# Performance work log

Hardware: AMD Instinct MI355X
Metric: run time of the kernel (lower is better)

The kernel has to match this reference:

```python
"""Hybrid decoder trunk: DEPTH layers, each = pre-RMSNorm -> one combined input projection -> three parallel
head groups (stick-breaking attention | Mamba-2 SSD | HGRN2) reading the same normalised input -> concatenation
over head groups -> one output projection (residual), then pre-RMSNorm squared-ReLU MLP (residual).
16 learned meta tokens are prepended before layer 0 and dropped at the end.

Inputs: x (BATCH, SEQ, D_MODEL) float32; learned parameters, per-layer ones stacked on a leading DEPTH axis.
Output: (BATCH, SEQ, D_MODEL).
"""
import math
import jax
import jax.numpy as jnp
from jax import lax
import numpy as np

D_MODEL = 1024
BATCH = 8
SEQ = 4096
DEPTH = 2

N_META = 16
CHUNK = 128
PAD = CHUNK - N_META
HEAD_DIM = 64
SB_HEADS = 4
SB_W = SB_HEADS * HEAD_DIM
SSD_HEADS = 8
SSD_W = SSD_HEADS * HEAD_DIM
SSD_GROUPS = 2
SSD_STATE = 128
SSD_CONV = 4
SSD_CONV_DIM = SSD_W + 2 * SSD_GROUPS * SSD_STATE
HG_HEADS = 4
HG_DK = 64
HG_DV = 64
HG_W = HG_HEADS * HG_DV
D_MIX = SB_W + SSD_W + HG_W
D_FF = 4 * D_MODEL
EPS = 1e-6
TINY = 1e-30
IN_SIZES = (SB_W, SB_W, SB_W,
            SSD_W, SSD_W, SSD_GROUPS * SSD_STATE, SSD_GROUPS * SSD_STATE, SSD_HEADS,
            HG_HEADS * HG_DK, HG_HEADS * HG_DK, HG_W, HG_W)
D_IN = 3 * SB_W + 2 * SSD_W + 2 * SSD_GROUPS * SSD_STATE + SSD_HEADS + 2 * HG_HEADS * HG_DK + 2 * HG_W


def rmsnorm(x, w):
    xf = x.astype(jnp.float32)
    y = xf * lax.rsqrt(jnp.mean(xf * xf, axis=-1, keepdims=True) + EPS)
    return (y * w.astype(jnp.float32)).astype(x.dtype)


def causal_depthwise_conv(u, w, b):
    y = lax.conv_general_dilated(
        u, w[:, None, :].astype(u.dtype), window_strides=(1,), padding=[(w.shape[0] - 1, 0)],
        dimension_numbers=('NWC', 'WIO', 'NWC'), feature_group_count=u.shape[-1])
    return y + b.astype(u.dtype)


def to_chunks(t):
    b, l = t.shape[:2]
    return jnp.moveaxis(t.reshape((b, l // CHUNK, CHUNK) + t.shape[2:]), 1, 0)


def from_chunks(t):
    n, b = t.shape[:2]
    return jnp.moveaxis(t, 0, 1).reshape((b, n * CHUNK) + t.shape[3:])


def masked_decay(seg, mask):
    return jnp.where(mask, jnp.exp(jnp.where(mask, seg, 0.0)), 0.0)


def stick_breaking_attention(q, k, v, valid):
    L, dh = q.shape[2], q.shape[3]
    scale = dh ** -0.5
    pos = jnp.arange(L)
    outs = []
    for blk in range(L // CHUNK):
        start, end = blk * CHUNK, (blk + 1) * CHUNK
        z = jnp.einsum('bhqd,bhkd->bhqk', q[:, :, start:end], k[:, :, :end]).astype(jnp.float32) * scale
        mask = (pos[None, :end] < pos[start:end, None]) & valid[None, :end]
        log_keep = jnp.where(mask, jax.nn.log_sigmoid(-z), 0.0)
        csum = jnp.cumsum(log_keep, axis=-1)
        log_w = jax.nn.log_sigmoid(z) + (csum[..., -1:] - csum)
        w = jnp.where(mask, jnp.exp(jnp.where(mask, log_w, 0.0)), 0.0)
        outs.append(jnp.einsum('bhqk,bhkd->bhqd', w.astype(v.dtype), v[:, :, :end]))
    return jnp.concatenate(outs, axis=2)


def stick_breaking_group(q, k, v, q_norm, k_norm, out_norm, valid):
    bsz, L, _ = q.shape
    shp = (bsz, L, SB_HEADS, HEAD_DIM)
    qh = jnp.transpose(rmsnorm(q.reshape(shp), q_norm), (0, 2, 1, 3))
    kh = jnp.transpose(rmsnorm(k.reshape(shp), k_norm), (0, 2, 1, 3))
    vh = jnp.transpose(v.reshape(shp), (0, 2, 1, 3))
    o = jnp.transpose(stick_breaking_attention(qh, kh, vh, valid), (0, 2, 1, 3))
    return rmsnorm(o, out_norm).reshape(bsz, L, SB_W)


def ssd_chunked(xdt, a, bm, cm):
    bsz = xdt.shape[0]
    rep = SSD_HEADS // SSD_GROUPS
    causal = jnp.tril(jnp.ones((CHUNK, CHUNK), dtype=bool))

    def step(state, inp):
        a_c, x_c, b_c, c_c = inp
        acum = jnp.cumsum(a_c, axis=1)
        seg = acum[:, :, None, :] - acum[:, None, :, :]
        decay = masked_decay(seg, causal[None, :, :, None])
        cb = jnp.repeat(jnp.einsum('btgn,bsgn->btsg', c_c, b_c), rep, axis=-1)
        y_diag = jnp.einsum('btsh,bshp->bthp', cb * decay, x_c)
        c_h = jnp.repeat(c_c, rep, axis=2)
        b_h = jnp.repeat(b_c, rep, axis=2)
        y_off = jnp.einsum('bthn,bhpn->bthp', c_h, state) * jnp.exp(acum)[..., None]
        w_end = jnp.exp(acum[:, -1:, :] - acum)
        state = state * jnp.exp(acum[:, -1, :])[:, :, None, None] + jnp.einsum('bshn,bsh,bshp->bhpn', b_h, w_end, x_c)
        return state, y_diag + y_off

    state0 = jnp.zeros((bsz, SSD_HEADS, HEAD_DIM, SSD_STATE), jnp.float32)
    xs = tuple(to_chunks(t.astype(jnp.float32)) for t in (a, xdt, bm, cm))
    _, y = lax.scan(step, state0, xs)
    return from_chunks(y)


def ssd_group(z, xs, bm, cm, dt_raw, conv_w, conv_b, dt_bias, a_log, d_skip, norm_w, vmask):
    bsz, L, _ = xs.shape
    f32 = jnp.float32
    xbc = jax.nn.silu(causal_depthwise_conv(jnp.concatenate([xs, bm, cm], axis=-1) * vmask, conv_w, conv_b))
    xs, bm, cm = jnp.split(xbc, [SSD_W, SSD_W + SSD_GROUPS * SSD_STATE], axis=-1)
    dt = jax.nn.softplus(dt_raw.astype(f32) + dt_bias.astype(f32)) * vmask.astype(f32)
    a_neg = -jnp.exp(a_log.astype(f32))
    xh = xs.reshape(bsz, L, SSD_HEADS, HEAD_DIM).astype(f32)
    y = ssd_chunked(xh * dt[..., None], dt * a_neg,
                    bm.reshape(bsz, L, SSD_GROUPS, SSD_STATE), cm.reshape(bsz, L, SSD_GROUPS, SSD_STATE))
    y = y + xh * d_skip.astype(f32)[:, None]
    y = y.reshape(bsz, L, SSD_W) * jax.nn.silu(z.astype(f32))
    y = rmsnorm(y.reshape(bsz, L, SSD_GROUPS, SSD_W // SSD_GROUPS), norm_w)
    return y.reshape(bsz, L, SSD_W).astype(z.dtype)


def hgrn2_chunked(q, k, v, log_f):
    bsz = q.shape[0]
    causal = jnp.tril(jnp.ones((CHUNK, CHUNK), dtype=bool))

    def step(S, inp):
        q_c, k_c, v_c, g_c = inp
        gcum = jnp.cumsum(g_c, axis=1)
        seg = gcum[:, :, None] - gcum[:, None, :]
        decay = masked_decay(seg, causal[None, :, :, None, None])
        scores = jnp.einsum('bthk,btshk,bshk->btsh', q_c, decay, k_c)
        o_intra = jnp.einsum('btsh,bshv->bthv', scores, v_c)
        o_inter = jnp.einsum('bthk,bhkv->bthv', q_c * jnp.exp(gcum), S)
        k_end = k_c * jnp.exp(gcum[:, -1:] - gcum)
        S = S * jnp.exp(gcum[:, -1])[..., None] + jnp.einsum('bshk,bshv->bhkv', k_end, v_c)
        return S, o_intra + o_inter

    S0 = jnp.zeros((bsz, HG_HEADS, HG_DK, HG_DV), jnp.float32)
    _, o = lax.scan(step, S0, tuple(to_chunks(t) for t in (q, k, v, log_f)))
    return from_chunks(o)


def hgrn2_group(q, f_logit, i_in, g, lb, out_norm, valid):
    bsz, L, _ = q.shape
    f32 = jnp.float32
    fl = f_logit.astype(f32)
    keep = valid[None, :, None]
    f = lb + (1.0 - lb) * jax.nn.sigmoid(fl)
    log_f = jnp.where(keep, jnp.log(jnp.maximum(f, TINY)), 0.0)
    k = jnp.where(keep, (1.0 - lb) * jax.nn.sigmoid(-fl), 0.0)
    v = jnp.where(keep, i_in.astype(f32), 0.0)
    qf = jax.nn.silu(q.astype(f32))
    shp = (bsz, L, HG_HEADS, HG_DK)
    o = hgrn2_chunked(qf.reshape(shp), k.reshape(shp), v.reshape(bsz, L, HG_HEADS, HG_DV), log_f.reshape(shp))
    o = rmsnorm(o, out_norm) * jax.nn.silu(g.astype(f32)).reshape(bsz, L, HG_HEADS, HG_DV)
    return o.reshape(bsz, L, HG_W).astype(q.dtype)


def setup_inputs(seed: int = 0) -> dict:
    key = jax.random.key(seed)
    ks = jax.random.split(key, 19)
    f32 = jnp.float32

    def normal(k, shape, scale):
        return scale * jax.random.normal(k, shape, f32)

    def gain(k, shape):
        return 1.0 + 0.01 * jax.random.normal(k, shape, f32)

    dt_init = jnp.exp(jax.random.uniform(ks[10], (DEPTH, SSD_HEADS), f32,
                                         minval=math.log(1e-3), maxval=math.log(1e-1)))
    return {
        'x': normal(ks[0], (BATCH, SEQ, D_MODEL), 1.0),
        'meta_tokens': normal(ks[1], (N_META, D_MODEL), 1.0),
        'hg_lb_logits': normal(ks[2], (DEPTH, HG_HEADS * HG_DK), 0.5),
        'norm_mix_w': gain(ks[3], (DEPTH, D_MODEL)),
        'w_in': normal(ks[4], (DEPTH, D_MODEL, D_IN), D_MODEL ** -0.5),
        'sb_q_norm': gain(ks[5], (DEPTH, HEAD_DIM)),
        'sb_k_norm': gain(ks[6], (DEPTH, HEAD_DIM)),
        'sb_out_norm': gain(ks[7], (DEPTH, SB_HEADS, HEAD_DIM)),
        'ssd_conv_w': normal(ks[8], (DEPTH, SSD_CONV, SSD_CONV_DIM), SSD_CONV ** -0.5),
        'ssd_conv_b': normal(ks[9], (DEPTH, SSD_CONV_DIM), 0.01),
        'ssd_dt_bias': dt_init + jnp.log(-jnp.expm1(-dt_init)),
        'ssd_A_log': jnp.log(jax.random.uniform(ks[11], (DEPTH, SSD_HEADS), f32, minval=1.0, maxval=16.0)),
        'ssd_D': gain(ks[12], (DEPTH, SSD_HEADS)),
        'ssd_norm_w': gain(ks[13], (DEPTH, SSD_GROUPS, SSD_W // SSD_GROUPS)),
        'hg_out_norm': gain(ks[14], (DEPTH, HG_HEADS, HG_DV)),
        'w_out': normal(ks[15], (DEPTH, D_MIX, D_MODEL), D_MIX ** -0.5),
        'norm_mlp_w': gain(ks[16], (DEPTH, D_MODEL)),
        'w_up': normal(ks[17], (DEPTH, D_MODEL, D_FF), D_MODEL ** -0.5),
        'w_down': normal(ks[18], (DEPTH, D_FF, D_MODEL), D_FF ** -0.5),
    }


def reference(x, meta_tokens, hg_lb_logits, norm_mix_w, w_in, sb_q_norm, sb_k_norm, sb_out_norm,
              ssd_conv_w, ssd_conv_b, ssd_dt_bias, ssd_A_log, ssd_D, ssd_norm_w, hg_out_norm,
              w_out, norm_mlp_w, w_up, w_down):
    bsz = x.shape[0]
    dtype = x.dtype
    lead = jnp.concatenate([jnp.zeros((PAD, D_MODEL), dtype), meta_tokens.astype(dtype)], axis=0)
    h = jnp.concatenate([jnp.broadcast_to(lead[None], (bsz, CHUNK, D_MODEL)), x], axis=1)
    L = h.shape[1]
    valid = jnp.arange(L) >= PAD
    vmask = valid[None, :, None].astype(dtype)
    probs = jax.nn.softmax(hg_lb_logits.astype(jnp.float32), axis=0)
    lbs = jnp.concatenate([jnp.zeros_like(probs[0:1]), jnp.cumsum(probs, axis=0)[:-1]], axis=0)
    split_at = np.cumsum(IN_SIZES)[:-1].tolist()
    for l in range(DEPTH):
        hn = rmsnorm(h, norm_mix_w[l])
        proj = hn @ w_in[l]
        (q_sb, k_sb, v_sb, z_ssd, x_ssd, b_ssd, c_ssd, dt_ssd,
         q_hg, f_hg, i_hg, g_hg) = jnp.split(proj, split_at, axis=-1)
        o_sb = stick_breaking_group(q_sb, k_sb, v_sb, sb_q_norm[l], sb_k_norm[l], sb_out_norm[l], valid)
        o_ssd = ssd_group(z_ssd, x_ssd, b_ssd, c_ssd, dt_ssd, ssd_conv_w[l], ssd_conv_b[l], ssd_dt_bias[l],
                          ssd_A_log[l], ssd_D[l], ssd_norm_w[l], vmask)
        o_hg = hgrn2_group(q_hg, f_hg, i_hg, g_hg, lbs[l], hg_out_norm[l], valid)
        h = h + jnp.concatenate([o_sb, o_ssd, o_hg], axis=-1) @ w_out[l]
        hn = rmsnorm(h, norm_mlp_w[l])
        h = h + jnp.square(jax.nn.relu(hn @ w_up[l])) @ w_down[l]
    return h[:, CHUNK:]
```

## Files before the change

kernel.hip:

```cpp
#include <hip/hip_runtime.h>
#include <hip/hip_cooperative_groups.h>
#include <cstdio>
#include <cstdint>
namespace cg = cooperative_groups;
namespace pg8 {
#define PG8_LAS __attribute__((address_space(3)))
typedef unsigned short bf16_t;
typedef short bf16x8 __attribute__((ext_vector_type(8)));
typedef float f32x4 __attribute__((ext_vector_type(4)));
typedef unsigned u32x4 __attribute__((ext_vector_type(4)));
constexpr int BM = 256, BK = 64, HALF = 128, HTB = HALF * BK * 2  , STAGE_BYTES = 8 * HTB, NXCD = 8, WGM = 8;

__host__ __device__ __forceinline__ int lds_byte(int r, int c) { const int st = (r >> 4) * 2 + (c >> 5), rr = r & 15, cc = c & 31, ob = rr * 64 + cc * 2; return st * 1024 + (ob ^ (((ob >> 9) & 1) << 5)); }
__host__ __device__ __forceinline__ void stage_rc(int b, int& R, int& C) { const int st = b / 1024, sb = b % 1024, swz = sb ^ (((sb >> 9) & 1) << 5); R = (st >> 1) * 16 + swz / 64; C = (st & 1) * 32 + (swz % 64) / 2; }
__host__ __device__ __forceinline__ int perm32(int rho) { const int n = rho >> 4, i = rho & 15; return 8 * (i >> 2) + 4 * n + (i & 3); }

struct Unit { int pm, pn; };
struct Gemm { const bf16_t* A; const bf16_t* Bt; int M, N, K; };

struct StaticOrder {
    int nM, nN, nwg, G, c;
    __host__ __device__ void init(int M, int N, int G_, int c_) { nM = M / BM; nN = N / BM; nwg = nM * nN; G = G_; c = c_; }
    __host__ __device__ bool next(int i, Unit& u) const {
        const long L = (long)i * G + c; if (L >= nwg) return false;
// ... 423 lines not shown
    { const size_t rowk = rowof(b, 32 * qblk + r); const bf16* kp = proj + rowk * LDP + C_KSB + hd * 64; const bf16* vp = proj + rowk * LDP + C_VSB + hd * 64;
#pragma unroll
      for (int kk = 0; kk < 4; ++kk) { kraw[kk] = *(const u32x4*)(kp + 16 * kk + 8 * h); vraw[kk] = *(const u32x4*)(vp + 16 * kk + 8 * h); } }
    { const int kt1 = qblk > 3 ? qblk - 1 : 3; const size_t rowk = rowof(b, 32 * kt1 + r); const bf16* kp = proj + rowk * LDP + C_KSB + hd * 64; const bf16* vp = proj + rowk * LDP + C_VSB + hd * 64;
#pragma unroll
      for (int kk = 0; kk < 4; ++kk) { kn1[kk] = *(const u32x4*)(kp + 16 * kk + 8 * h); vn1[kk] = *(const u32x4*)(vp + 16 * kk + 8 * h); } }
    bf16x8 qf[4];
    {
        const bf16* qp = proj + rowq * LDP + C_QSB + hd * 64;
        u32x4 raw[4]; float ss = 0.f; f32x4 gq[4][2], gk[4][2];
#pragma unroll
        for (int kk = 0; kk < 4; ++kk) { raw[kk] = *(const u32x4*)(qp + 16 * kk + 8 * h);
            gq[kk][0] = *(const f32x4*)(qn + 16 * kk + 8 * h); gq[kk][1] = *(const f32x4*)(qn + 16 * kk + 8 * h + 4); gk[kk][0] = *(const f32x4*)(kn + 16 * kk + 8 * h); gk[kk][1] = *(const f32x4*)(kn + 16 * kk + 8 * h + 4); }
#pragma unroll
        for (int kk = 0; kk < 4; ++kk)
#pragma unroll
            for (int e = 0; e < 4; ++e) { const float a = bflo(raw[kk][e]), c = bfhi(raw[kk][e]); ss += a * a + c * c; }
        ss += __shfl_xor(ss, 32);
        const float rs = __builtin_amdgcn_rsqf(ss * (1.f / 64.f) + EPS) * (0.125f * 1.4426950408889634f);
#pragma unroll
        for (int kk = 0; kk < 4; ++kk) { u32x4 p;
#pragma unroll
            for (int e = 0; e < 4; ++e) { const float g0 = gq[kk][e >> 1][(2 * e) & 3] * gk[kk][e >> 1][(2 * e) & 3], g1 = gq[kk][e >> 1][(2 * e + 1) & 3] * gk[kk][e >> 1][(2 * e + 1) & 3]; p[e] = pk2(bflo(raw[kk][e]) * rs * g0, bfhi(raw[kk][e]) * rs * g1); }
            qf[kk] = __builtin_bit_cast(bf16x8, p); }
    }
    bf16x8 T0, T1;
#pragma unroll
    for (int j = 0; j < 8; ++j) { const int k0 = 8 * (j >> 2) + 4 * h + (j & 3); T0[j] = (k0 > r) ? (short)0x3F80 : (short)0; T1[j] = (16 + k0 > r) ? (short)0x3F80 : (short)0; }
    float R = 0.f; f32x16 o0 = zero16(), o1 = zero16();
    for (int kt = qblk; kt >= 3; --kt) {
#pragma unroll
        for (int kk = 0; kk < 4; ++kk)
#pragma unroll
            for (int e = 0; e < 4; ++e) { const int d = 16 * kk + 8 * h + 2 * e;
                *(LAS unsigned short*)(WL + d * VT_PITCH + r * 2) = (unsigned short)(vraw[kk][e] & 0xffffu);
                *(LAS unsigned short*)(WL + (d + 1) * VT_PITCH + r * 2) = (unsigned short)(vraw[kk][e] >> 16); }
        bf16x8 kf[4];
        { float ss = 0.f;
#pragma unroll
            for (int kk = 0; kk < 4; ++kk) { kf[kk] = __builtin_bit_cast(bf16x8, kraw[kk]);
#pragma unroll
                for (int e = 0; e < 4; ++e) { const float a = bflo(kraw[kk][e]), c = bfhi(kraw[kk][e]); ss += a * a + c * c; } }
            ss += __shfl_xor(ss, 32);
            *(LAS float*)(WL + 5120 + r * 4) = __builtin_amdgcn_rsqf(ss * (1.f / 64.f) + EPS); }
        {
            const int kt2 = kt - 2 >= 3 ? kt - 2 : 3;
            const size_t rowk = rowof(b, 32 * kt2 + r); const bf16* kp = proj + rowk * LDP + C_KSB + hd * 64; const bf16* vp = proj + rowk * LDP + C_VSB + hd * 64;
#pragma unroll
            for (int kk = 0; kk < 4; ++kk) { kraw[kk] = kn1[kk]; vraw[kk] = vn1[kk]; kn1[kk] = *(const u32x4*)(kp + 16 * kk + 8 * h); vn1[kk] = *(const u32x4*)(vp + 16 * kk + 8 * h); } }
        f32x16 zt = zero16();
#pragma unroll
        for (int kk = 0; kk < 4; ++kk) zt = MFMA32(kf[kk], qf[kk], zt);
        f32x16 lk, lh, ll; float tot = 0.f; unsigned vmask = 0u;
#pragma unroll
        for (int i = 0; i < 16; ++i) { const int ka = 32 * kt + crow(i, h); const bool valid = (ka < tq) && (ka >= NPAD); vmask |= valid ? (1u << i) : 0u;
            const float z = zt[i] * *(const LAS float*)(WL + 5120 + crow(i, h) * 4); const float e = __builtin_amdgcn_exp2f(-fabsf(z)); const float l = __builtin_amdgcn_logf(1.f + e);
            const float ls = fminf(z, 0.f) - l;
            const float lkv = valid ? (fminf(-z, 0.f) - l) : 0.f;
            lk[i] = lkv; tot += lkv; zt[i] = ls; }
#pragma unroll
        for (int i = 0; i < 16; i += 2) { const unsigned ph = pk2(lk[i], lk[i + 1]); lh[i] = bflo(ph); lh[i + 1] = bfhi(ph); ll[i] = lk[i] - lh[i]; ll[i + 1] = lk[i + 1] - lh[i + 1]; }
        f32x16 st = zero16();
        st = MFMA32(T0, pack8<0>(lh), st); st = MFMA32(T1, pack8<1>(lh), st); st = MFMA32(T0, pack8<0>(ll), st); st = MFMA32(T1, pack8<1>(ll), st);
        f32x16 wv;
#pragma unroll
        for (int i = 0; i < 16; ++i) { const float lw = zt[i] + st[i] + R; wv[i] = ((vmask >> i) & 1u) ? __builtin_amdgcn_exp2f(lw) : 0.f; }
        const bf16x8 wb0 = pack8<0>(wv), wb1 = pack8<1>(wv);
        {
            const bf16x8 a00 = lds_frag_perm(WL + r * VT_PITCH + (4 * h) * 2), a01 = lds_frag_perm(WL + r * VT_PITCH + (16 + 4 * h) * 2);
            const bf16x8 a10 = lds_frag_perm(WL + (r + 32) * VT_PITCH + (4 * h) * 2), a11 = lds_frag_perm(WL + (r + 32) * VT_PITCH + (16 + 4 * h) * 2);
            o0 = MFMA32(a00, wb0, o0); o0 = MFMA32(a01, wb1, o0); o1 = MFMA32(a10, wb0, o1); o1 = MFMA32(a11, wb1, o1);
        }
        tot += __shfl_xor(tot, 32); R += tot;
        if (__all(R < -153.f)) break;
    }
    float ss = 0.f;
#pragma unroll
    for (int i = 0; i < 16; ++i) ss += o0[i] * o0[i] + o1[i] * o1[i];
    ss += __shfl_xor(ss, 32);
    const float sc = __builtin_amdgcn_rsqf(ss * (1.f / 64.f) + EPS);
    const float* on = P.in[I_SBON] + layer * 256 + hd * 64;
#pragma unroll
    for (int g4 = 0; g4 < 4; ++g4) { const int d0 = 8 * g4 + 4 * h;
        const f32x4 w0 = *(const f32x4*)(on + d0), w1 = *(const f32x4*)(on + 32 + d0);
        u32x2 a, c; a.x = pk2(o0[4 * g4] * sc * w0[0], o0[4 * g4 + 1] * sc * w0[1]); a.y = pk2(o0[4 * g4 + 2] * sc * w0[2], o0[4 * g4 + 3] * sc * w0[3]);
        c.x = pk2(o1[4 * g4] * sc * w1[0], o1[4 * g4 + 1] * sc * w1[1]); c.y = pk2(o1[4 * g4 + 2] * sc * w1[2], o1[4 * g4 + 3] * sc * w1[3]);
        *(u32x2*)(mixrow + hd * 64 + d0) = a; *(u32x2*)(mixrow + hd * 64 + 32 + d0) = c; }
}

constexpr int B_ACUM = 0, B_DTV = 512, B_DTW = 1024, B_BIMG = 2048, B_CIMG = B_BIMG + 32 * 272, B_XT = B_CIMG + 32 * 272, BLOB_BYTES = B_XT + 256 * 80, BLOB_PIECES = BLOB_BYTES / 1024;
static_assert(BLOB_BYTES == 39 * 1024, "blob = 39 DMA pieces");
constexpr int S1_BT = 40960;
constexpr int NCH = 129;
DI unsigned char* ssd_blob(const Params& P, int b, int c, int g) { return P.ws + ((b < 4) ? WS_BLOB1 : WS_BLOB2) + (size_t)(((b & 3) * NCH + (c - 3)) * 2 + g) * BLOB_BYTES; }
#define VMWAIT0() asm volatile("s_waitcnt vmcnt(0)" ::: "memory")
#define LBAR() do { asm volatile("s_waitcnt lgkmcnt(0)" ::: "memory"); __builtin_amdgcn_s_barrier(); asm volatile("" ::: "memory"); } while (0)

constexpr int P_RAW = 51200;
DI void ssd_issue_raw(const bf16* proj, size_t rb, int g, ldsp L  , int w, int lane) {
    const int coloff = lane < 32 ? (C_X + g * 256 + lane * 8) : (lane < 48 ? (C_B + g * 128 + (lane - 32) * 8) : (C_C + g * 128 + (lane - 48) * 8));
#pragma unroll
    for (int q = 0; q < 4; ++q) { const int s = 4 * w + q;
        __builtin_amdgcn_global_load_lds((const unsigned*)(proj + (rb + s) * LDP + coloff), (LAS unsigned*)(L + s * 1024), 16, 0, 0); }
}
DI bf16x8 scale_frag(bf16x8 f, ldsp sc);
DI void ssd_sw1(const Params& P, int layer, ldsp L, int b, int g, int seg) {
    int tid_ = threadIdx.x; asm volatile("" : "+v"(tid_));
    const int tid = tid_, lane = tid & 63, w = __builtin_amdgcn_readfirstlane(tid >> 6);
    const int r = lane & 31, h = lane >> 5, hl = w >> 1, pt = w & 1;
    const bf16* proj = (const bf16*)(P.ws + WS_PROJ);
    const int c_begin = (seg == 0) ? 3 : 4 + 16 * seg, c_end = 20 + 16 * seg;
    unsigned short dtraw = 0, dtnext = 0;
    { const size_t rb0 = rowof(b, 32 * c_begin); ssd_issue_raw(proj, rb0, g, L + P_RAW, w, lane); if (tid < 128) dtraw = proj[(rb0 + (tid & 31)) * LDP + C_DT + 4 * g + ((tid >> 5) & 3)]; }
    int col, ch;
    if (tid < 256) { col = C_X + g * 256 + tid; ch = g * 256 + tid; } else if (tid < 384) { col = C_B + g * 128 + (tid - 256); ch = 512 + g * 128 + (tid - 256); } else { col = C_C + g * 128 + (tid - 384); ch = 768 + g * 128 + (tid - 384); }
    const float* cw = P.in[I_CONVW] + (size_t)layer * 4 * 1024;
    const float cw0 = cw[ch], cw1 = cw[1024 + ch], cw2 = cw[2048 + ch], cw3 = cw[3072 + ch], cb = P.in[I_CONVB][layer * 1024 + ch];
    float um3 = 0.f, um2 = 0.f, um1 = 0.f;
    if (seg > 0) { const size_t r3 = rowof(b, 32 * c_begin - 3); um3 = bf2f(proj[r3 * LDP + col]); um2 = bf2f(proj[(r3 + 1) * LDP + col]); um1 = bf2f(proj[(r3 + 2) * LDP + col]); }
    const int hl2 = (tid >> 5) & 3, s2 = tid & 31, head2 = 4 * g + hl2;
    const float dtb = P.in[I_DTB][layer * 8 + head2], aneg = -fexp(P.in[I_ALOG][layer * 8 + head2]);
    f32x16 st[4]; st[0] = zero16(); st[1] = zero16(); st[2] = zero16(); st[3] = zero16();
    float* Eb = (float*)(P.ws + WS_SSDE); float* Db = (float*)(P.ws + WS_SEGD);
    const int ub = ((b * 2 + g) * NSEG) * 8 + w;
    float logD = 0.f;
    VMWAIT0(); __syncthreads();
    const int xrow = (hl * 64 + 32 * pt + r) * 80;
    for (int c = c_begin; c < c_end; ++c) {
        const int t0 = 32 * c;
        const ldsp RW = L + P_RAW + (((c - c_begin) & 1) ? 32768 : 0);
        if (c + 1 < c_end) { const size_t rbn = rowof(b, t0 + 32); ssd_issue_raw(proj, rbn, g, L + P_RAW + (((c - c_begin) & 1) ? 0 : 32768), w, lane); if (tid < 128) dtnext = proj[(rbn + s2) * LDP + C_DT + head2]; }
        if (tid < 128) {
            const float dr = bf2f(dtraw) + dtb;
            const float dt = (t0 + s2 >= NPAD) ? (fmaxf(dr, 0.f) + log1pf(fexp(-fabsf(dr)))) : 0.f;
            float x = dt * aneg;
#pragma unroll
            for (int off = 1; off < 32; off <<= 1) { const float y = __builtin_bit_cast(float, __builtin_amdgcn_ds_bpermute(((s2 >= off) ? (lane - off) : lane) << 2, __builtin_bit_cast(int, x))); if (s2 >= off) x += y; }
            const float a31 = __builtin_bit_cast(float, __builtin_amdgcn_ds_bpermute((lane | 31) << 2, __builtin_bit_cast(int, x)));
            *(LAS float*)(L + B_ACUM + (hl2 * 32 + s2) * 4) = x; *(LAS float*)(L + B_DTV + (hl2 * 32 + s2) * 4) = dt; *(LAS float*)(L + B_DTW + (hl2 * 32 + s2) * 4) = dt * fexp(a31 - x);
        }
        {
            unsigned pb[16];
#pragma unroll
            for (int s = 0; s < 32; s += 2) { float a[2];
#pragma unroll
                for (int q = 0; q < 2; ++q) { const float u = (t0 + s + q >= NPAD) ? bf2f(*(const LAS unsigned short*)(RW + (s + q) * 1024 + tid * 2)) : 0.f;
                    const float cv = cb + cw0 * um3 + cw1 * um2 + cw2 * um1 + cw3 * u; um3 = um2; um2 = um1; um1 = u; a[q] = cv * __builtin_amdgcn_rcpf(1.f + fexp(-cv)); }
                const unsigned pp = pk2(a[0], a[1]); pb[s >> 1] = pp;
                if (tid >= 256) { const int img = (tid < 384) ? B_BIMG : B_CIMG; const int n = (tid < 384) ? (tid - 256) : (tid - 384);
                    *(LAS unsigned short*)(L + img + s * 272 + n * 2) = (unsigned short)(pp & 0xffffu); *(LAS unsigned short*)(L + img + (s + 1) * 272 + n * 2) = (unsigned short)(pp >> 16); } }
            if (tid < 384) { const int base = (tid < 256) ? (B_XT + tid * 80) : (S1_BT + (tid - 256) * 80);
#pragma unroll
                for (int q = 0; q < 4; ++q) *(LAS u32x4*)(L + base + q * 16) = (u32x4){pb[4 * q], pb[4 * q + 1], pb[4 * q + 2], pb[4 * q + 3]}; }
        }
        LBAR();
        VMWAIT0();
        {
            u32x4* gb = (u32x4*)ssd_blob(P, b, c, g);
            for (int i = tid; i < BLOB_BYTES / 16; i += 512) gb[i] = *(const LAS u32x4*)(L + i * 16);
        }
        {
            const float a31_ = *(const LAS float*)(L + B_ACUM + (hl * 32 + 31) * 4); logD += a31_;
            const float dec = fexp(a31_);
            const bf16x8 xw0 = scale_frag(lds_frag16(L + B_XT + xrow + (8 * h) * 2), L + B_DTW + (hl * 32 + 8 * h) * 4);
            const bf16x8 xw1 = scale_frag(lds_frag16(L + B_XT + xrow + (16 + 8 * h) * 2), L + B_DTW + (hl * 32 + 16 + 8 * h) * 4);
#pragma unroll
            for (int nt = 0; nt < 4; ++nt) {
#pragma unroll
                for (int i = 0; i < 16; ++i) st[nt][i] *= dec;
                st[nt] = MFMA32(lds_frag16(L + S1_BT + (32 * nt + r) * 80 + (8 * h) * 2), xw0, st[nt]);
                st[nt] = MFMA32(lds_frag16(L + S1_BT + (32 * nt + r) * 80 + (16 + 8 * h) * 2), xw1, st[nt]); }
        }
        LBAR();
        dtraw = dtnext;
    }
    {
        float* e = Eb + (size_t)(ub + 8 * seg) * 4096 + lane;
#pragma unroll
        for (int nt = 0; nt < 4; ++nt)
#pragma unroll
            for (int ii = 0; ii < 16; ++ii) e[(nt * 16 + ii) * 64] = st[nt][ii];
        if (lane == 0) Db[ub + 8 * seg] = fexp(logD);
    }
}

constexpr int W_SSQ = 3 * BLOB_BYTES, W_END = W_SSQ + 1024;
static_assert(W_END <= LDS_BAR, "ssd sweep lds");
DI void ssd_issue_blob(const unsigned char* gb, ldsp dst, int w, int lane) {
    for (int pc = w; pc < BLOB_PIECES; pc += 8) __builtin_amdgcn_global_load_lds((const unsigned*)(gb + pc * 1024 + lane * 16), (LAS unsigned*)(dst + pc * 1024), 16, 0, 0);
}
DI bf16x8 scale_frag(bf16x8 f, ldsp sc) {
    const u32x4 u = __builtin_bit_cast(u32x4, f); const f32x4 s0 = *(const LAS f32x4*)sc, s1 = *(const LAS f32x4*)(sc + 16);
    u32x4 o; o[0] = pk2(bflo(u[0]) * s0[0], bfhi(u[0]) * s0[1]); o[1] = pk2(bflo(u[1]) * s0[2], bfhi(u[1]) * s0[3]); o[2] = pk2(bflo(u[2]) * s1[0], bfhi(u[2]) * s1[1]); o[3] = pk2(bflo(u[3]) * s1[2], bfhi(u[3]) * s1[3]);
    return __builtin_bit_cast(bf16x8, o);
}
template <int MODE  >
DI void ssd_unit(const Params& P, int layer, ldsp L, int b, int g, int seg) {
    int tid_ = threadIdx.x; asm volatile("" : "+v"(tid_));
    const int tid = tid_, lane = tid & 63, w = __builtin_amdgcn_readfirstlane(tid >> 6);
    const int r = lane & 31, h = lane >> 5, hl = w >> 1, pt = w & 1, head = 4 * g + hl;
    const bf16* proj = (const bf16*)(P.ws + WS_PROJ); bf16* mix = (bf16*)(P.ws + WS_MIX);
    const float dsk = P.in[I_D][layer * 8 + head];
    const float* nw = P.in[I_SSDNW] + layer * 512 + g * 256 + hl * 64 + 32 * pt;
    f32x4 wnr[4];
#pragma unroll
    for (int g4 = 0; g4 < 4; ++g4) wnr[g4] = *(const f32x4*)(nw + 8 * g4 + 4 * h);
    f32x16 st[4]; st[0] = zero16(); st[1] = zero16(); st[2] = zero16(); st[3] = zero16();
    const int c_begin = (seg == 0) ? 3 : 4 + 16 * seg, c_end = 20 + 16 * seg;
    float* Eb = (float*)(P.ws + WS_SSDE); float* Db = (float*)(P.ws + WS_SEGD);
    const int ub = ((b * 2 + g) * NSEG) * 8 + w;
    ssd_issue_blob(ssd_blob(P, b, c_begin, g), L, w, lane);
    if (c_begin + 1 < c_end) ssd_issue_blob(ssd_blob(P, b, c_begin + 1, g), L + BLOB_BYTES, w, lane);
    if (MODE == 1) {
        for (int i = 0; i < seg; ++i) { const float d = Db[ub + 8 * i]; const float* e = Eb + (size_t)(ub + 8 * i) * 4096 + lane;
#pragma unroll
            for (int nt = 0; nt < 4; ++nt)
#pragma unroll
                for (int ii = 0; ii < 16; ++ii) st[nt][ii] = st[nt][ii] * d + e[(nt * 16 + ii) * 64]; }
    }
    VMWAIT0(); __syncthreads();
    float logD = 0.f;
    const int xrow = (hl * 64 + 32 * pt + r) * 80;
    u32x2 pend[4]; bf16* pend_row = nullptr;
    int slot = 0;
    for (int c = c_begin; c < c_end; ++c) {
        const ldsp I = L + slot * BLOB_BYTES;
        const size_t rowbase = rowof(b, 32 * c);
        u32x2 zr[4];
        if (MODE == 1) {
#pragma unroll
            for (int g4 = 0; g4 < 4; ++g4) zr[g4] = *(const u32x2*)(proj + (rowbase + r) * LDP + C_Z + head * 64 + 32 * pt + 8 * g4 + 4 * h); }
        if (MODE == 1 && pend_row) {
#pragma unroll
            for (int g4 = 0; g4 < 4; ++g4) *(u32x2*)(pend_row + 8 * g4 + 4 * h) = pend[g4]; }
        if (c + 2 < c_end) { const int s2_ = slot + 2 >= 3 ? slot - 1 : slot + 2; ssd_issue_blob(ssd_blob(P, b, c + 2, g), L + s2_ * BLOB_BYTES, w, lane); }
        f32x16 y = zero16(), yo = zero16(); float acum_t = 0.f;
        if (MODE == 1) {
            acum_t = *(const LAS float*)(I + B_ACUM + (hl * 32 + r) * 4);
            f32x16 gt = zero16();
#pragma unroll
            for (int ks = 0; ks < 8; ++ks) gt = MFMA32(lds_frag16(I + B_BIMG + r * 272 + (16 * ks + 8 * h) * 2), lds_frag16(I + B_CIMG + r * 272 + (16 * ks + 8 * h) * 2), gt);
#pragma unroll
            for (int i = 0; i < 16; ++i) { const int s = crow(i, h); const float as = *(const LAS float*)(I + B_ACUM + (hl * 32 + s) * 4), ds = *(const LAS float*)(I + B_DTV + (hl * 32 + s) * 4);
                gt[i] = (s <= r) ? gt[i] * fexp(acum_t - as) * ds : 0.f; }
            y = MFMA32(lds_frag_perm(I + B_XT + xrow + (4 * h) * 2), pack8<0>(gt), y);
            y = MFMA32(lds_frag_perm(I + B_XT + xrow + (16 + 4 * h) * 2), pack8<1>(gt), y);
#pragma unroll
            for (int nt = 0; nt < 4; ++nt) {
                yo = MFMA32(pack8<0>(st[nt]), lds_frag_perm(I + B_CIMG + r * 272 + (32 * nt + 4 * h) * 2), yo);
                yo = MFMA32(pack8<1>(st[nt]), lds_frag_perm(I + B_CIMG + r * 272 + (32 * nt + 16 + 4 * h) * 2), yo); }
        }
        const float eat = fexp(acum_t);
        const float a31_ = *(const LAS float*)(I + B_ACUM + (hl * 32 + 31) * 4); logD += a31_;
        const float dec = fexp(a31_);
        const bf16x8 xw0 = scale_frag(lds_frag16(I + B_XT + xrow + (8 * h) * 2), I + B_DTW + (hl * 32 + 8 * h) * 4);
        const bf16x8 xw1 = scale_frag(lds_frag16(I + B_XT + xrow + (16 + 8 * h) * 2), I + B_DTW + (hl * 32 + 16 + 8 * h) * 4);
#pragma unroll
        for (int nt = 0; nt < 4; ++nt) {
#pragma unroll
            for (int i = 0; i < 16; ++i) st[nt][i] *= dec;
            st[nt] = MFMA32(lds_frag_tr(I + B_BIMG, 272, 8 * h, 32 * nt, lane), xw0, st[nt]);
            st[nt] = MFMA32(lds_frag_tr(I + B_BIMG, 272, 16 + 8 * h, 32 * nt, lane), xw1, st[nt]); }
        if (MODE == 1) {
            float ss = 0.f;
#pragma unroll
            for (int i = 0; i < 16; ++i) { const int pl = 32 * pt + crow(i, h);
                const float xv = bf2f(*(const LAS unsigned short*)(I + B_XT + (hl * 64 + pl) * 80 + r * 2));
                const unsigned zw = zr[i >> 2][(i & 3) >> 1]; const float zv = (i & 1) ? bfhi(zw) : bflo(zw);
                float v = y[i] + eat * yo[i] + xv * dsk; v *= zv * __builtin_amdgcn_rcpf(1.f + fexp(-zv)); y[i] = v; ss += v * v; }
            ss += __shfl_xor(ss, 32);
            if (h == 0) *(LAS float*)(L + W_SSQ + (w * 32 + r) * 4) = ss;
            LBAR();
            float tot = 0.f;
#pragma unroll
            for (int q = 0; q < 8; ++q) tot += *(const LAS float*)(L + W_SSQ + (q * 32 + r) * 4);
            const float sc = __builtin_amdgcn_rsqf(tot * (1.f / 256.f) + EPS);
            pend_row = mix + (rowbase + r) * DM + 256 + head * 64 + 32 * pt;
#pragma unroll
            for (int g4 = 0; g4 < 4; ++g4) { const f32x4 wn = wnr[g4];
                u32x2 o; o.x = pk2(y[4 * g4] * sc * wn[0], y[4 * g4 + 1] * sc * wn[1]); o.y = pk2(y[4 * g4 + 2] * sc * wn[2], y[4 * g4 + 3] * sc * wn[3]);
                pend[g4] = o; }
        }
        if (c + 2 < c_end) { if (w < 7) asm volatile("s_waitcnt vmcnt(5)" ::: "memory"); else asm volatile("s_waitcnt vmcnt(4)" ::: "memory"); }
        else VMWAIT0();
        LBAR();
        slot = slot == 2 ? 0 : slot + 1;
    }
    if (MODE == 1 && pend_row) {
#pragma unroll
        for (int g4 = 0; g4 < 4; ++g4) *(u32x2*)(pend_row + 8 * g4 + 4 * h) = pend[g4]; }
    if (MODE == 0) {
        float* e = Eb + (size_t)(ub + 8 * seg) * 4096 + lane;
#pragma unroll
        for (int nt = 0; nt < 4; ++nt)
#pragma unroll
            for (int ii = 0; ii < 16; ++ii) e[(nt * 16 + ii) * 64] = st[nt][ii];
        if (lane == 0) Db[ub + 8 * seg] = fexp(logD);
    }
    __syncthreads();
}

constexpr int H_DK = 0, H_SSQ = 1024, H_HT = 2048, H_QIMG = 4096, H_KIMG = H_QIMG + 128 * 144, H_KHT = H_KIMG + 128 * 144, H_VT = H_KHT + 256 * 80, H_RAWF = H_VT + 256 * 80, H_RAWQ = H_RAWF + 16384, H_RAWI = H_RAWQ + 16384, H_RAWG = H_RAWI + 16384, H_END = H_RAWG + 16384;
static_assert(H_END <= LDS_BAR, "hgrn lds");
DI void hg_issue(const bf16* proj, size_t rb, ldsp L, int w, int lane, bool with_g) {
#pragma unroll
    for (int q = 0; q < 2; ++q) { const int s0 = 4 * w + 2 * q; const bf16* src = proj + (rb + s0 + (lane >> 5)) * LDP + (lane & 31) * 8;
        __builtin_amdgcn_global_load_lds((const unsigned*)(src + C_FHG), (LAS unsigned*)(L + H_RAWF + s0 * 512), 16, 0, 0);
        if (with_g) __builtin_amdgcn_global_load_lds((const unsigned*)(src + C_QHG), (LAS unsigned*)(L + H_RAWQ + s0 * 512), 16, 0, 0);
        __builtin_amdgcn_global_load_lds((const unsigned*)(src + C_IHG), (LAS unsigned*)(L + H_RAWI + s0 * 512), 16, 0, 0);
        if (with_g) __builtin_amdgcn_global_load_lds((const unsigned*)(src + C_GHG), (LAS unsigned*)(L + H_RAWG + s0 * 512), 16, 0, 0); }
}

template <int MODE>
DI void hgrn_unit(const Params& P, int layer, ldsp L, int b, int seg) {
    int tid_ = threadIdx.x; asm volatile("" : "+v"(tid_));
    const int tid = tid_, lane = tid & 63, w = __builtin_amdgcn_readfirstlane(tid >> 6);
    const int r = lane & 31, h = lane >> 5, hl = w >> 1, pt = w & 1;
    const bf16* proj = (const bf16*)(P.ws + WS_PROJ); bf16* mix = (bf16*)(P.ws + WS_MIX);
    const int j = tid & 255;
    hg_issue(proj, rowof(b, 32 * ((seg == 0) ? 3 : 4 + 8 * seg)), L, w, lane, MODE == 1);
    float lb = 0.f;
    if (layer == 1) { const float l0 = P.in[I_LBL][j], l1 = P.in[I_LBL][256 + j]; lb = 1.f / (1.f + fexp(l1 - l0)); }
    const float oml = 1.f - lb;
    const float* onw = P.in[I_HGON] + layer * 256 + hl * 64 + 32 * pt;
    f32x16 st[2]; st[0] = zero16(); st[1] = zero16();
    f32x16 dacc[2];
#pragma unroll
    for (int i = 0; i < 16; ++i) { dacc[0][i] = 1.f; dacc[1][i] = 1.f; }
    const int c_begin = (seg == 0) ? 3 : 4 + 8 * seg, c_end = 12 + 8 * seg;
    float* Eb = (float*)(P.ws + WS_HGE); float* Db = (float*)(P.ws + WS_HGD);
    const int ub = (b * NSEG_HG) * 8 + w;
    if (MODE == 1) {
        for (int i = 0; i < seg; ++i) { const float* e = Eb + (size_t)(ub + 8 * i) * 2048 + lane; const float* d = Db + (size_t)(ub + 8 * i) * 2048 + lane;
#pragma unroll
            for (int nt = 0; nt < 2; ++nt)
#pragma unroll
                for (int ii = 0; ii < 16; ++ii) st[nt][ii] = st[nt][ii] * d[(nt * 16 + ii) * 64] + e[(nt * 16 + ii) * 64]; }
    }
    VMWAIT0(); __syncthreads();
    const int hf = tid >> 8, hlx = j >> 6, k = j & 63;
    for (int c = c_begin; c < c_end; ++c) {
        const int t0 = 32 * c; const size_t rowbase = rowof(b, t0);
        u32x2 gr[4];
        if (MODE == 1) {
#pragma unroll
            for (int g4 = 0; g4 < 4; ++g4) gr[g4] = *(const LAS u32x2*)(L + H_RAWG + r * 512 + (hl * 64 + 32 * pt + 8 * g4 + 4 * h) * 2); }
        float bc[16], kk[16]; float run = 0.f;
#pragma unroll
        for (int s8 = 0; s8 < 16; ++s8) { const int s = 16 * hf + s8; const bool valid = (t0 + s >= NPAD); const float fl = bf2f(*(const LAS unsigned short*)(L + H_RAWF + s * 512 + j * 2));
            const float e = fexp(-fl); const float sg = __builtin_amdgcn_rcpf(1.f + e);
            const float f = lb + oml * sg; const float lf = valid ? flog(fmaxf(f, 1e-30f)) : 0.f;
            run += lf; bc[s8] = run; kk[s8] = valid ? oml * (1.f - sg) : 0.f; }
        *(LAS float*)(L + H_HT + (hf * 256 + j) * 4) = run;
        __syncthreads();
        {
            const float tot0 = *(const LAS float*)(L + H_HT + j * 4), tot1 = *(const LAS float*)(L + H_HT + (256 + j) * 4);
            const float boff = hf ? tot0 : 0.f, b31 = tot0 + tot1;
            unsigned ph[8], pv[8];
#pragma unroll
            for (int s8 = 0; s8 < 16; s8 += 2) { float kh[2];
#pragma unroll
                for (int q = 0; q < 2; ++q) { const int s = 16 * hf + s8 + q; const float bcs = bc[s8 + q] + boff;
                    if (MODE == 1) {
                        const float qv = bf2f(*(const LAS unsigned short*)(L + H_RAWQ + s * 512 + j * 2)); const float qs = qv * __builtin_amdgcn_rcpf(1.f + fexp(-qv));
                        const float eb = fexp(bcs);
                        *(LAS unsigned short*)(L + H_QIMG + (hlx * 32 + s) * 144 + k * 2) = f2bf1(qs * eb);
                        *(LAS unsigned short*)(L + H_KIMG + (hlx * 32 + s) * 144 + k * 2) = f2bf1(kk[s8 + q] * fexp(fminf(-bcs, 80.f))); }
                    kh[q] = kk[s8 + q] * fexp(b31 - bcs); }
                ph[s8 >> 1] = pk2(kh[0], kh[1]);
                const int s = 16 * hf + s8;
                const unsigned lo = (t0 + s >= NPAD) ? (unsigned)*(const LAS unsigned short*)(L + H_RAWI + s * 512 + j * 2) : 0u;
                const unsigned hi = (t0 + s + 1 >= NPAD) ? (unsigned)*(const LAS unsigned short*)(L + H_RAWI + (s + 1) * 512 + j * 2) : 0u;
                pv[s8 >> 1] = lo | (hi << 16); }
#pragma unroll
            for (int q = 0; q < 2; ++q) { *(LAS u32x4*)(L + H_KHT + j * 80 + hf * 32 + q * 16) = (u32x4){ph[4 * q], ph[4 * q + 1], ph[4 * q + 2], ph[4 * q + 3]};
                *(LAS u32x4*)(L + H_VT + j * 80 + hf * 32 + q * 16) = (u32x4){pv[4 * q], pv[4 * q + 1], pv[4 * q + 2], pv[4 * q + 3]}; }
            if (hf == 0) *(LAS float*)(L + H_DK + j * 4) = fexp(b31);
        }
        __syncthreads();
        if (c + 1 < c_end) hg_issue(proj, rowof(b, t0 + 32), L, w, lane, MODE == 1);
        const int vrow = (hl * 64 + 32 * pt + r) * 80;
        f32x16 y = zero16();
        if (MODE == 1) {
        f32x16 gt = zero16();
#pragma unroll
        for (int ks = 0; ks < 4; ++ks) gt = MFMA32(lds_frag16(L + H_KIMG + (hl * 32 + r) * 144 + (16 * ks + 8 * h) * 2), lds_frag16(L + H_QIMG + (hl * 32 + r) * 144 + (16 * ks + 8 * h) * 2), gt);
#pragma unroll
        for (int i = 0; i < 16; ++i) gt[i] = (crow(i, h) <= r) ? gt[i] : 0.f;
        y = MFMA32(lds_frag_perm(L + H_VT + vrow + (4 * h) * 2), pack8<0>(gt), y);
        y = MFMA32(lds_frag_perm(L + H_VT + vrow + (16 + 4 * h) * 2), pack8<1>(gt), y);
#pragma unroll
        for (int nt = 0; nt < 2; ++nt) {
            y = MFMA32(pack8<0>(st[nt]), lds_frag_perm(L + H_QIMG + (hl * 32 + r) * 144 + (32 * nt + 4 * h) * 2), y);
            y = MFMA32(pack8<1>(st[nt]), lds_frag_perm(L + H_QIMG + (hl * 32 + r) * 144 + (32 * nt + 16 + 4 * h) * 2), y); }
        }
#pragma unroll
        for (int nt = 0; nt < 2; ++nt) {
#pragma unroll
            for (int i = 0; i < 16; ++i) { const float dk_ = *(const LAS float*)(L + H_DK + (hl * 64 + 32 * nt + crow(i, h)) * 4); st[nt][i] *= dk_; if (MODE == 0) dacc[nt][i] *= dk_; }
            st[nt] = MFMA32(lds_frag16(L + H_KHT + (hl * 64 + 32 * nt + r) * 80 + (8 * h) * 2), lds_frag16(L + H_VT + vrow + (8 * h) * 2), st[nt]);
            st[nt] = MFMA32(lds_frag16(L + H_KHT + (hl * 64 + 32 * nt + r) * 80 + (16 + 8 * h) * 2), lds_frag16(L + H_VT + vrow + (16 + 8 * h) * 2), st[nt]); }
        if (MODE == 1) {
        float ss = 0.f;
#pragma unroll
        for (int i = 0; i < 16; ++i) ss += y[i] * y[i];
        ss += __shfl_xor(ss, 32);
        if (h == 0) *(LAS float*)(L + H_SSQ + (w * 32 + r) * 4) = ss;
        }
        VMWAIT0(); __syncthreads();
        if (MODE == 1) {
        const float tot = *(const LAS float*)(L + H_SSQ + ((2 * hl) * 32 + r) * 4) + *(const LAS float*)(L + H_SSQ + ((2 * hl + 1) * 32 + r) * 4);
        const float sc = __builtin_amdgcn_rsqf(tot * (1.f / 64.f) + EPS);
        bf16* mrow = mix + (rowbase + r) * DM + 768 + hl * 64 + 32 * pt;
#pragma unroll
        for (int g4 = 0; g4 < 4; ++g4) { const int p0 = 8 * g4 + 4 * h; const f32x4 wn = *(const f32x4*)(onw + p0);
            float o[4];
#pragma unroll
            for (int e = 0; e < 4; ++e) { const unsigned gw_ = gr[g4][e >> 1]; const float gv = (e & 1) ? bfhi(gw_) : bflo(gw_); o[e] = y[4 * g4 + e] * sc * wn[e] * (gv * __builtin_amdgcn_rcpf(1.f + fexp(-gv))); }
            u32x2 ov; ov.x = pk2(o[0], o[1]); ov.y = pk2(o[2], o[3]);
            *(u32x2*)(mrow + p0) = ov; }
        }
    }
    if (MODE == 0) {
        float* e = Eb + (size_t)(ub + 8 * seg) * 2048 + lane; float* d = Db + (size_t)(ub + 8 * seg) * 2048 + lane;
#pragma unroll
        for (int nt = 0; nt < 2; ++nt)
#pragma unroll
            for (int ii = 0; ii < 16; ++ii) { e[(nt * 16 + ii) * 64] = st[nt][ii]; d[(nt * 16 + ii) * 64] = dacc[nt][ii]; }
    }
}

constexpr unsigned SB_SPLIT = 4100u;
DI void sb_dynamic(const Params& P, int layer, ldsp L, int qi, unsigned u0, unsigned u1) {
    int t = threadIdx.x; asm volatile("" : "+v"(t)); const int lane = t & 63, wave = __builtin_amdgcn_readfirstlane(t >> 6);
    unsigned* ctr = (unsigned*)(P.ws + WS_CTL) + 64 * qi;
    for (;;) {
        unsigned u = 0u; if (lane == 0) u = atomicAdd(ctr, 1u);
        u = (unsigned)__builtin_amdgcn_readfirstlane((int)u) + u0;
        if (u >= u1) break;
        if (u < 4096u) { const int bh = (int)(u >> 7), qb = 131 - (int)(u & 127u); sb_unit(P, layer, L + wave * 8192, bh >> 2, bh & 3, qb, lane); }
        else sb_unit(P, layer, L + wave * 8192, 0, (int)(u - 4096u), 3, lane);
    }
}
constexpr int CW_FLAG = 8192;
DI void wg_signal(unsigned* flag) {
    asm volatile("s_waitcnt vmcnt(0)" ::: "memory"); __syncthreads();
    if (threadIdx.x == 0) { __builtin_amdgcn_fence(__ATOMIC_RELEASE, "agent"); asm volatile("s_waitcnt vmcnt(0)" ::: "memory"); (void)__hip_atomic_fetch_add(flag, 1u, __ATOMIC_RELAXED, __HIP_MEMORY_SCOPE_AGENT); }
}
DI void wg_wait(unsigned* flag, unsigned want) {
    if (threadIdx.x == 0) { unsigned sp = 0;
        while (__hip_atomic_load(flag, __ATOMIC_RELAXED, __HIP_MEMORY_SCOPE_AGENT) < want) { __builtin_amdgcn_s_sleep(2); if (++sp > (1u << 22)) break; }
        __builtin_amdgcn_fence(__ATOMIC_ACQUIRE, "agent"); asm volatile("s_waitcnt vmcnt(0)" ::: "memory"); }
    __syncthreads();
}
DI int bxo_() { int b = blockIdx.x; asm volatile("" : "+s"(b)); return b; }
DI void zero_rows(float* p) { int t = threadIdx.x; asm volatile("" : "+v"(t)); int nt = gridDim.x * 512; asm volatile("" : "+s"(nt)); for (int i = bxo_() * 512 + t; i < MROWS; i += nt) p[i] = 0.f; }
DI int bxo() { int b = blockIdx.x; asm volatile("" : "+s"(b)); return b; }
__global__ void __launch_bounds__(512, 2) mega_fwd(Params P) {
    extern __shared__ __attribute__((aligned(16))) unsigned char lds_raw[];
    cg::grid_group grid = cg::this_grid();
    ldsp L = (ldsp)lds_raw;
    const int G = gridDim.x;
    unsigned char* ws = P.ws;
    float* hlead = (float*)(ws + WS_HLEAD); float* ssqA = (float*)(ws + WS_SSQA); float* ssqB = (float*)(ws + WS_SSQB);
    bf16* hb = (bf16*)(ws + WS_HB); bf16* proj = (bf16*)(ws + WS_PROJ); bf16* mix = (bf16*)(ws + WS_MIX); bf16* hid = (bf16*)(ws + WS_HID);

    if (threadIdx.x < 2) *(LAS unsigned*)(L + LDS_BAR + 4 * threadIdx.x) = 0u;
    __syncthreads();
    (void)xcd_barrier_post((unsigned*)(P.ws + WS_CTL) + CW_BAR, (volatile LAS unsigned*)(L + LDS_BAR));
    if (P.ws == nullptr) grid.sync();
    { int t = threadIdx.x; asm volatile("" : "+v"(t)); prologue(P, L, t, t & 63, __builtin_amdgcn_readfirstlane(t >> 6)); }
#define GSYNC() do { XcdBarrier b_; b_.bar = (unsigned*)(P.ws + WS_CTL) + CW_BAR; b_.x = xb_xcc_id(); b_.st = (volatile LAS unsigned*)(L + LDS_BAR); xcd_barrier(b_); } while (0)
    GSYNC();
    for (int l = 0; l < 2; ++l) {
        unsigned char* wb = ws + WS_W + (size_t)l * W_LAYER;
        zero_rows(ssqB);
        { int t = threadIdx.x; asm volatile("" : "+v"(t)); if (bxo() == 255) { u32x4* pz = (u32x4*)(proj + (size_t)MMAIN * LDP); const u32x4 z = {0u, 0u, 0u, 0u}; for (int i = t; i < 16 * LDP / 8; i += 512) pz[i] = z; } }
        lead_gemm<0>(L, hb + (size_t)LEADROW * DM, (const bf16*)(wb + W_IN), LDP, DM, proj + (size_t)LEADROW * LDP, LDP, ssqA + LEADROW, nullptr, nullptr);
        { pg8::Gemm g{hb, (const bf16*)(wb + W_IN), MMAIN, LDP, DM}; pg8::StaticOrder S; S.init(MMAIN, LDP, G, bxo());
          pg8::EpiScale<0> E{proj, LDP, ssqA};
          pg8::gemm_phase<pg8::EpiScale<0>, pg8::StaticOrder, true, true>(L, g, S, E); }
        GSYNC();
        zero_rows(ssqA);
        { const int bx = bxo();
          unsigned* flg = (unsigned*)(P.ws + WS_CTL) + CW_FLAG + 64 * (32 * l);
          if (bx < 128) { const int bg = bx >> 3, sg = bx & 7;
              ssd_sw1(P, l, L, bg >> 1, bg & 1, sg); wg_signal(flg + 64 * bg); wg_wait(flg + 64 * bg, 8u);
              ssd_unit<1>(P, l, L, bg >> 1, bg & 1, sg); }
          else { const int q = bx - 128, hb_ = q >> 4, sg = q & 15;
              if (sg < 15) { hgrn_unit<0>(P, l, L, hb_, sg); wg_signal(flg + 64 * (16 + hb_)); }
              wg_wait(flg + 64 * (16 + hb_), 15u);
              hgrn_unit<1>(P, l, L, hb_, sg); }
          __syncthreads();
          sb_dynamic(P, l, L, 4 + 2 * l, 0u, 4100u);
          if (l == 0) convert_dynamic(P, L); }
        GSYNC();
        lead_gemm<2>(L, mix + (size_t)LEADROW * DM, (const bf16*)(wb + W_OUT), DM, DM, hb + (size_t)LEADROW * DM, DM, nullptr, hlead, ssqB + LEADROW);
        { pg8::Gemm g{mix, (const bf16*)(wb + W_OUT), MMAIN, DM, DM}; pg8::StaticOrder S; S.init(MMAIN, DM, G, bxo());
          pg8::EpiResid E{(l == 0) ? P.in[I_X] : (const float*)P.out, P.out, hb, ssqB};
          pg8::gemm_phase<pg8::EpiResid, pg8::StaticOrder, true, true>(L, g, S, E); }
        GSYNC();
        lead_gemm<1>(L, hb + (size_t)LEADROW * DM, (const bf16*)(wb + W_UP), DFF, DM, hid + (size_t)LEADROW * DFF, DFF, ssqB + LEADROW, nullptr, nullptr);
        { pg8::Gemm g{hb, (const bf16*)(wb + W_UP), MMAIN, DFF, DM}; pg8::StaticOrder S; S.init(MMAIN, DFF, G, bxo());
          pg8::EpiScale<1> E{hid, DFF, ssqB};
          pg8::gemm_phase<pg8::EpiScale<1>, pg8::StaticOrder, true, true>(L, g, S, E); }
        GSYNC();
        lead_gemm<2>(L, hid + (size_t)LEADROW * DFF, (const bf16*)(wb + W_DOWN), DM, DFF, hb + (size_t)LEADROW * DM, DM, nullptr, hlead, ssqA + LEADROW);
        { pg8::Gemm g{hid, (const bf16*)(wb + W_DOWN), MMAIN, DM, DFF}; pg8::StaticOrder S; S.init(MMAIN, DM, G, bxo());
          pg8::EpiResid E{(const float*)P.out, P.out, hb, ssqA};
          pg8::gemm_phase<pg8::EpiResid, pg8::StaticOrder, true, true>(L, g, S, E); }
        if (l == 0) GSYNC();
    }
}

extern "C" void kernel_launch(void* const* d_in, const int* in_sizes, int n_in, void* d_out, int out_size, void* d_ws, size_t ws_size, hipStream_t stream) {
    static int grid = 0;
    if (grid == 0) {
        if (n_in != 19 || out_size != NB * SEQ * DM || ws_size < WS_END) { fprintf(stderr, "kernel_launch: unexpected shapes (n_in %d out %d ws %zu)\n", n_in, out_size, ws_size); grid = -1; return; }
        int dev = 0, cus = 0, per_cu = 0;
        hipGetDevice(&dev); hipDeviceGetAttribute(&cus, hipDeviceAttributeMultiprocessorCount, dev);
        hipFuncSetAttribute((const void*)mega_fwd, hipFuncAttributeMaxDynamicSharedMemorySize, LDS_BYTES);
        hipOccupancyMaxActiveBlocksPerMultiprocessor(&per_cu, (const void*)mega_fwd, 512, LDS_BYTES);
        (void)hipGetLastError();
        if (per_cu < 1) per_cu = 1;
        grid = cus;
        if (grid > 256) grid = 256;
    }
    if (grid < 0) return;
    Params p{};
    for (int i = 0; i < 19; ++i) p.in[i] = (const float*)d_in[i];
    p.out = (float*)d_out; p.ws = (unsigned char*)d_ws;
    (void)hipMemsetAsync(d_ws, 0, 65536, stream);
    void* args[] = {&p};
    hipError_t e = hipLaunchCooperativeKernel((const void*)mega_fwd, dim3(grid), dim3(512), args, LDS_BYTES, stream);
    if (e != hipSuccess) fprintf(stderr, "cooperative launch failed: %s (grid %d)\n", hipGetErrorString(e), grid);
}
```

Baseline: 2.277 ms.

## Split HGRN2 prefetch into per-plane loads and defer output stores

The HGRN2 chunk loop now loads the raw projection planes individually. Each plane (f, q, i, g) is prefetched for the next chunk as soon as the current one has been consumed, instead of all at once after a full barrier. Barriers become LDS-only with partial vmcnt waits, and the gated output is buffered in registers and stored during the next iteration so global stores overlap compute. Output-norm weights are hoisted into registers. The stick-breaking dynamic scheduler also reorders unit indices so that the last query blocks of each head are grouped at the tail. The risk is subtle ordering and hazard errors in the partial waits, plus extra register pressure.

New measurement: 2.247 ms. No clear change (-1.3%).

```diff
diff --git a/kernel.hip b/kernel.hip
--- a/kernel.hip
+++ b/kernel.hip
@@ -749,13 +749,13 @@
 
 constexpr int H_DK = 0, H_SSQ = 1024, H_HT = 2048, H_QIMG = 4096, H_KIMG = H_QIMG + 128 * 144, H_KHT = H_KIMG + 128 * 144, H_VT = H_KHT + 256 * 80, H_RAWF = H_VT + 256 * 80, H_RAWQ = H_RAWF + 16384, H_RAWI = H_RAWQ + 16384, H_RAWG = H_RAWI + 16384, H_END = H_RAWG + 16384;
 static_assert(H_END <= LDS_BAR, "hgrn lds");
-DI void hg_issue(const bf16* proj, size_t rb, ldsp L, int w, int lane, bool with_g) {
+DI void hg_issue(const bf16* proj, size_t rb, ldsp L, int w, int lane, int planes  ) {
 #pragma unroll
     for (int q = 0; q < 2; ++q) { const int s0 = 4 * w + 2 * q; const bf16* src = proj + (rb + s0 + (lane >> 5)) * LDP + (lane & 31) * 8;
-        __builtin_amdgcn_global_load_lds((const unsigned*)(src + C_FHG), (LAS unsigned*)(L + H_RAWF + s0 * 512), 16, 0, 0);
-        if (with_g) __builtin_amdgcn_global_load_lds((const unsigned*)(src + C_QHG), (LAS unsigned*)(L + H_RAWQ + s0 * 512), 16, 0, 0);
-        __builtin_amdgcn_global_load_lds((const unsigned*)(src + C_IHG), (LAS unsigned*)(L + H_RAWI + s0 * 512), 16, 0, 0);
-        if (with_g) __builtin_amdgcn_global_load_lds((const unsigned*)(src + C_GHG), (LAS unsigned*)(L + H_RAWG + s0 * 512), 16, 0, 0); }
+        if (planes & 1) __builtin_amdgcn_global_load_lds((const unsigned*)(src + C_FHG), (LAS unsigned*)(L + H_RAWF + s0 * 512), 16, 0, 0);
+        if (planes & 2) __builtin_amdgcn_global_load_lds((const unsigned*)(src + C_QHG), (LAS unsigned*)(L + H_RAWQ + s0 * 512), 16, 0, 0);
+        if (planes & 4) __builtin_amdgcn_global_load_lds((const unsigned*)(src + C_IHG), (LAS unsigned*)(L + H_RAWI + s0 * 512), 16, 0, 0);
+        if (planes & 8) __builtin_amdgcn_global_load_lds((const unsigned*)(src + C_GHG), (LAS unsigned*)(L + H_RAWG + s0 * 512), 16, 0, 0); }
 }
 
 template <int MODE>
@@ -765,7 +765,7 @@
     const int r = lane & 31, h = lane >> 5, hl = w >> 1, pt = w & 1;
     const bf16* proj = (const bf16*)(P.ws + WS_PROJ); bf16* mix = (bf16*)(P.ws + WS_MIX);
     const int j = tid & 255;
-    hg_issue(proj, rowof(b, 32 * ((seg == 0) ? 3 : 4 + 8 * seg)), L, w, lane, MODE == 1);
+    hg_issue(proj, rowof(b, 32 * ((seg == 0) ? 3 : 4 + 8 * seg)), L, w, lane, MODE == 1 ? 15 : 5);
     float lb = 0.f;
     if (layer == 1) { const float l0 = P.in[I_LBL][j], l1 = P.in[I_LBL][256 + j]; lb = 1.f / (1.f + fexp(l1 - l0)); }
     const float oml = 1.f - lb;
@@ -786,6 +786,10 @@
     }
     VMWAIT0(); __syncthreads();
     const int hf = tid >> 8, hlx = j >> 6, k = j & 63;
+    u32x2 pend[4]; bf16* pend_row = nullptr;
+    f32x4 onr[4];
+#pragma unroll
+    for (int g4 = 0; g4 < 4; ++g4) onr[g4] = *(const f32x4*)(onw + 8 * g4 + 4 * h);
     for (int c = c_begin; c < c_end; ++c) {
         const int t0 = 32 * c; const size_t rowbase = rowof(b, t0);
         u32x2 gr[4];
@@ -799,7 +803,11 @@
             const float f = lb + oml * sg; const float lf = valid ? flog(fmaxf(f, 1e-30f)) : 0.f;
             run += lf; bc[s8] = run; kk[s8] = valid ? oml * (1.f - sg) : 0.f; }
         *(LAS float*)(L + H_HT + (hf * 256 + j) * 4) = run;
-        __syncthreads();
+        VMWAIT0(); LBAR();
+        if (MODE == 1 && pend_row) {
+#pragma unroll
+            for (int g4 = 0; g4 < 4; ++g4) *(u32x2*)(pend_row + 8 * g4 + 4 * h) = pend[g4]; }
+        if (c + 1 < c_end) hg_issue(proj, rowof(b, t0 + 32), L, w, lane, MODE == 1 ? 9 : 1);
         {
             const float tot0 = *(const LAS float*)(L + H_HT + j * 4), tot1 = *(const LAS float*)(L + H_HT + (256 + j) * 4);
             const float boff = hf ? tot0 : 0.f, b31 = tot0 + tot1;
@@ -824,8 +832,8 @@
                 *(LAS u32x4*)(L + H_VT + j * 80 + hf * 32 + q * 16) = (u32x4){pv[4 * q], pv[4 * q + 1], pv[4 * q + 2], pv[4 * q + 3]}; }
             if (hf == 0) *(LAS float*)(L + H_DK + j * 4) = fexp(b31);
         }
-        __syncthreads();
-        if (c + 1 < c_end) hg_issue(proj, rowof(b, t0 + 32), L, w, lane, MODE == 1);
+        LBAR();
+        if (c + 1 < c_end) hg_issue(proj, rowof(b, t0 + 32), L, w, lane, MODE == 1 ? 6 : 4);
         const int vrow = (hl * 64 + 32 * pt + r) * 80;
         f32x16 y = zero16();
         if (MODE == 1) {
@@ -854,20 +862,26 @@
         ss += __shfl_xor(ss, 32);
         if (h == 0) *(LAS float*)(L + H_SSQ + (w * 32 + r) * 4) = ss;
         }
-        VMWAIT0(); __syncthreads();
+        if (c + 1 < c_end) { if (MODE == 1) asm volatile("s_waitcnt vmcnt(4)" ::: "memory"); else asm volatile("s_waitcnt vmcnt(2)" ::: "memory"); }
+        else VMWAIT0();
+        LBAR();
         if (MODE == 1) {
         const float tot = *(const LAS float*)(L + H_SSQ + ((2 * hl) * 32 + r) * 4) + *(const LAS float*)(L + H_SSQ + ((2 * hl + 1) * 32 + r) * 4);
         const float sc = __builtin_amdgcn_rsqf(tot * (1.f / 64.f) + EPS);
         bf16* mrow = mix + (rowbase + r) * DM + 768 + hl * 64 + 32 * pt;
 #pragma unroll
-        for (int g4 = 0; g4 < 4; ++g4) { const int p0 = 8 * g4 + 4 * h; const f32x4 wn = *(const f32x4*)(onw + p0);
+        for (int g4 = 0; g4 < 4; ++g4) { const f32x4 wn = onr[g4];
             float o[4];
 #pragma unroll
             for (int e = 0; e < 4; ++e) { const unsigned gw_ = gr[g4][e >> 1]; const float gv = (e & 1) ? bfhi(gw_) : bflo(gw_); o[e] = y[4 * g4 + e] * sc * wn[e] * (gv * __builtin_amdgcn_rcpf(1.f + fexp(-gv))); }
             u32x2 ov; ov.x = pk2(o[0], o[1]); ov.y = pk2(o[2], o[3]);
-            *(u32x2*)(mrow + p0) = ov; }
-        }
-    }
+            pend[g4] = ov; }
+        pend_row = mrow;
+        }
+    }
+    if (MODE == 1 && pend_row) {
+#pragma unroll
+        for (int g4 = 0; g4 < 4; ++g4) *(u32x2*)(pend_row + 8 * g4 + 4 * h) = pend[g4]; }
     if (MODE == 0) {
         float* e = Eb + (size_t)(ub + 8 * seg) * 2048 + lane; float* d = Db + (size_t)(ub + 8 * seg) * 2048 + lane;
 #pragma unroll
@@ -885,7 +899,8 @@
         unsigned u = 0u; if (lane == 0) u = atomicAdd(ctr, 1u);
         u = (unsigned)__builtin_amdgcn_readfirstlane((int)u) + u0;
         if (u >= u1) break;
-        if (u < 4096u) { const int bh = (int)(u >> 7), qb = 131 - (int)(u & 127u); sb_unit(P, layer, L + wave * 8192, bh >> 2, bh & 3, qb, lane); }
+        if (u < 3904u) { const int bh = (int)(u / 122u), qb = 131 - (int)(u % 122u); sb_unit(P, layer, L + wave * 8192, bh >> 2, bh & 3, qb, lane); }
+        else if (u < 4096u) { const unsigned v = u - 3904u; const int bh = (int)(v / 6u), qb = 9 - (int)(v % 6u); sb_unit(P, layer, L + wave * 8192, bh >> 2, bh & 3, qb, lane); }
         else sb_unit(P, layer, L + wave * 8192, 0, (int)(u - 4096u), 3, lane);
     }
 }
```
